# Performance work log

Hardware: AMD Instinct MI355X
Metric: run time of the kernel (lower is better)

The kernel has to match this reference:

```python
"""Two-layer YOCO-style hybrid streaming-encoder trunk.

Layer 0 (self part): RMSNorm -> differential attention (two softmax maps per head,
learned lambda, per-head RMS sub-norm) with a shared T5 relative-position bias and a
block-causal chunk mask -> residual; RMSNorm -> squared-ReLU MLP -> residual.
Shared K/V: RMSNorm of the residual stream after the last mixer-A layer (including
its MLP) -> keys, values and per-head forget-gate cumulative log-decay, computed once.
Layer 1 (cross part): RMSNorm -> own query projection -> forgetting attention over the
shared K/V (logit[t,s] += c[t] - c[s], frame-causal s <= t) -> residual; RMSNorm ->
squared-ReLU MLP -> residual. Final RMSNorm.

Input x: (BATCH, SEQ, D_MODEL) float32. Output: (BATCH, SEQ, D_MODEL).
"""
import math
import jax, jax.numpy as jnp
from jax import lax

D_MODEL = 2048
BATCH = 2
SEQ = 16384
DEPTH = 2

CHUNK = 64
Q_BLOCK = 128
N_A_LAYERS = DEPTH // 2
N_B_LAYERS = DEPTH - N_A_LAYERS
HEAD_DIM = 128
DIFF_HEADS = D_MODEL // (2 * HEAD_DIM)
DIFF_VDIM = 2 * HEAD_DIM
FOX_HEADS = D_MODEL // HEAD_DIM
D_FF = 4 * D_MODEL
REL_BUCKETS = 32
REL_MAX_DIST = 128
NORM_EPS = 1e-6
SUBLN_EPS = 1e-5
NEG = -1e30


def rmsnorm(x, g, eps=NORM_EPS):
    xf = x.astype(jnp.float32)
    y = xf * lax.rsqrt(jnp.mean(xf * xf, axis=-1, keepdims=True) + eps)
    return (y * g.astype(jnp.float32)).astype(x.dtype)


def t5_bucket(rel):
    """Bidirectional T5 bucket of rel = key_pos - query_pos (int32)."""
    half = REL_BUCKETS // 2
    max_exact = half // 2
    ret = jnp.where(rel > 0, half, 0)
    n = jnp.abs(rel)
    nf = jnp.maximum(n, 1).astype(jnp.float32)
    large = max_exact + (jnp.log(nf / max_exact) / math.log(REL_MAX_DIST / max_exact)
                         * (half - max_exact)).astype(jnp.int32)
    large = jnp.minimum(large, half - 1)
    return ret + jnp.where(n < max_exact, n, large)


def diff_attention(h, w_qkv, lq1, lk1, lq2, lk2, subln_g, rel_table, lambda_init):
    """Differential attention with T5 bias and block-causal chunk mask.
    h: (B,S,D) normalised input. Returns per-head normalised outputs (B,S,D)."""
    B, S, _ = h.shape
    nb = S // Q_BLOCK
    q, k, v = jnp.split(h @ w_qkv, 3, axis=-1)
    q = q.reshape(B, nb, Q_BLOCK, DIFF_HEADS, 2, HEAD_DIM).transpose(1, 0, 3, 4, 2, 5)
    k = k.reshape(B, S, DIFF_HEADS, 2, HEAD_DIM).transpose(0, 2, 3, 1, 4)
    v = v.reshape(B, S, DIFF_HEADS, DIFF_VDIM).transpose(0, 2, 1, 3)
    f32 = jnp.float32
    lam = (jnp.exp(jnp.sum(lq1.astype(f32) * lk1.astype(f32)))
           - jnp.exp(jnp.sum(lq2.astype(f32) * lk2.astype(f32))) + lambda_init)
    key_pos = jnp.arange(S, dtype=jnp.int32)
    scale = HEAD_DIM ** -0.5

    def block(args):
        qi, bi = args
        q_pos = bi * Q_BLOCK + jnp.arange(Q_BLOCK, dtype=jnp.int32)
        s = jnp.einsum('bhcqd,bhckd->bhcqk', qi, k).astype(f32) * scale
        rel = key_pos[None, :] - q_pos[:, None]
        bias = jnp.transpose(rel_table[t5_bucket(rel)], (2, 0, 1)).astype(f32)
        mask = (key_pos[None, :] // CHUNK) <= (q_pos[:, None] // CHUNK)
        s = jnp.where(mask, s + bias[None, :, None], NEG)
        p = jax.nn.softmax(s, axis=-1)
        a = p[:, :, 0] - lam * p[:, :, 1]
        return jnp.einsum('bhqk,bhkv->bhqv', a.astype(v.dtype), v)

    o = lax.map(block, (q, jnp.arange(nb, dtype=jnp.int32)))
    o = rmsnorm(o, subln_g, SUBLN_EPS) * (1.0 - lambda_init)
    return o.transpose(1, 0, 3, 2, 4).reshape(B, S, D_MODEL)


def shared_kv(h, g, w_k, w_v, w_f, b_f):
    """Shared keys/values/cumulative log-forget from the residual stream."""
    B, S, _ = h.shape
    hn = rmsnorm(h, g)
    k = (hn @ w_k).reshape(B, S, FOX_HEADS, HEAD_DIM).transpose(0, 2, 1, 3)
    v = (hn @ w_v).reshape(B, S, FOX_HEADS, HEAD_DIM).transpose(0, 2, 1, 3)
    log_f = jax.nn.log_sigmoid((hn @ w_f + b_f).astype(jnp.float32))
    c = jnp.cumsum(log_f, axis=1).transpose(0, 2, 1)
    return k, v, c


def forgetting_attention(h, w_q, k, v, c):
    """FoX attention: softmax(q.k/sqrt(d) + c[t] - c[s]) over s <= t."""
    B, S, _ = h.shape
    nb = S // Q_BLOCK
    q = (h @ w_q).reshape(B, nb, Q_BLOCK, FOX_HEADS, HEAD_DIM).transpose(1, 0, 3, 2, 4)
    cq = c.reshape(B, FOX_HEADS, nb, Q_BLOCK).transpose(2, 0, 1, 3)
    key_pos = jnp.arange(S, dtype=jnp.int32)
    scale = HEAD_DIM ** -0.5

    def block(args):
        qi, ci, bi = args
        q_pos = bi * Q_BLOCK + jnp.arange(Q_BLOCK, dtype=jnp.int32)
        s = jnp.einsum('bhqd,bhkd->bhqk', qi, k).astype(jnp.float32) * scale
        mask = key_pos[None, :] <= q_pos[:, None]
        s = jnp.where(mask, s + ci[..., None] - c[:, :, None, :], NEG)
        p = jax.nn.softmax(s, axis=-1)
        return jnp.einsum('bhqk,bhkd->bhqd', p.astype(v.dtype), v)

    o = lax.map(block, (q, cq, jnp.arange(nb, dtype=jnp.int32)))
    return o.transpose(1, 0, 3, 2, 4).reshape(B, S, D_MODEL)


def sq_relu_mlp(h, w_in, w_out):
    return jnp.square(jax.nn.relu(h @ w_in)) @ w_out


def setup_inputs(seed: int = 0) -> dict:
    key = jax.random.key(seed)
    ks = jax.random.split(key, 24)
    D = D_MODEL
    nrm = jax.random.normal
    f32 = jnp.float32
    return {
        "x": nrm(ks[0], (BATCH, SEQ, D), f32),
        "rel_bias_table": 0.5 * nrm(ks[1], (REL_BUCKETS, DIFF_HEADS), f32),
        "attn_norm_g": 1.0 + 0.02 * nrm(ks[2], (DEPTH, D), f32),
        "mlp_norm_g": 1.0 + 0.02 * nrm(ks[3], (DEPTH, D), f32),
        "w_qkv_a": nrm(ks[4], (N_A_LAYERS, D, 3 * D), f32) * D ** -0.5,
        "lam_q1": 0.1 * nrm(ks[5], (N_A_LAYERS, HEAD_DIM), f32),
        "lam_k1": 0.1 * nrm(ks[6], (N_A_LAYERS, HEAD_DIM), f32),
        "lam_q2": 0.1 * nrm(ks[7], (N_A_LAYERS, HEAD_DIM), f32),
        "lam_k2": 0.1 * nrm(ks[8], (N_A_LAYERS, HEAD_DIM), f32),
        "subln_g": 1.0 + 0.02 * nrm(ks[9], (N_A_LAYERS, DIFF_VDIM), f32),
        "w_o_a": nrm(ks[10], (N_A_LAYERS, D, D), f32) * D ** -0.5,
        "kv_norm_g": 1.0 + 0.02 * nrm(ks[11], (D,), f32),
        "w_k_b": nrm(ks[12], (D, D), f32) * D ** -0.5,
        "w_v_b": nrm(ks[13], (D, D), f32) * D ** -0.5,
        "w_f_b": nrm(ks[14], (D, FOX_HEADS), f32) * D ** -0.5,
        "b_f_b": 2.0 + 0.1 * nrm(ks[15], (FOX_HEADS,), f32),
        "w_q_b": nrm(ks[16], (N_B_LAYERS, D, D), f32) * D ** -0.5,
        "w_o_b": nrm(ks[17], (N_B_LAYERS, D, D), f32) * D ** -0.5,
        "w_mlp_in": nrm(ks[18], (DEPTH, D, D_FF), f32) * D ** -0.5,
        "w_mlp_out": nrm(ks[19], (DEPTH, D_FF, D), f32) * D_FF ** -0.5,
        "final_norm_g": 1.0 + 0.02 * nrm(ks[20], (D,), f32),
    }


def reference(x, rel_bias_table, attn_norm_g, mlp_norm_g, w_qkv_a, lam_q1, lam_k1,
              lam_q2, lam_k2, subln_g, w_o_a, kv_norm_g, w_k_b, w_v_b, w_f_b, b_f_b,
              w_q_b, w_o_b, w_mlp_in, w_mlp_out, final_norm_g):
    h = x
    k_sh = v_sh = c_sh = None
    for layer in range(DEPTH):
        hn = rmsnorm(h, attn_norm_g[layer])
        if layer < N_A_LAYERS:
            i = layer
            lambda_init = 0.8 - 0.6 * math.exp(-0.3 * layer)
            o = diff_attention(hn, w_qkv_a[i], lam_q1[i], lam_k1[i], lam_q2[i], lam_k2[i],
                               subln_g[i], rel_bias_table, lambda_init)
            h = h + o @ w_o_a[i]
        else:
            j = layer - N_A_LAYERS
            if j == 0:
                k_sh, v_sh, c_sh = shared_kv(h, kv_norm_g, w_k_b, w_v_b, w_f_b, b_f_b)
            o = forgetting_attention(hn, w_q_b[j], k_sh, v_sh, c_sh)
            h = h + o @ w_o_b[j]
        hn = rmsnorm(h, mlp_norm_g[layer])
        h = h + sq_relu_mlp(hn, w_mlp_in[layer], w_mlp_out[layer])
    return rmsnorm(h, final_norm_g)
```

## Files before the change

kernel.hip:

```cpp
#include <hip/hip_runtime.h>
#include <hip/hip_cooperative_groups.h>
#include <cstdio>
#include <cstdint>
namespace cg = cooperative_groups;
namespace pg8 {
#define PG8_LAS __attribute__((address_space(3)))
typedef unsigned short bf16_t;
typedef short bf16x8 __attribute__((ext_vector_type(8)));
typedef float f32x4 __attribute__((ext_vector_type(4)));
typedef unsigned u32x4 __attribute__((ext_vector_type(4)));
constexpr int BM = 256, BK = 64, HALF = 128, HTB = HALF * BK * 2  , STAGE_BYTES = 8 * HTB, NXCD = 8, WGM = 8;

__host__ __device__ __forceinline__ int lds_byte(int r, int c) { const int st = (r >> 4) * 2 + (c >> 5), rr = r & 15, cc = c & 31, ob = rr * 64 + cc * 2; return st * 1024 + (ob ^ (((ob >> 9) & 1) << 5)); }
__host__ __device__ __forceinline__ void stage_rc(int b, int& R, int& C) { const int st = b / 1024, sb = b % 1024, swz = sb ^ (((sb >> 9) & 1) << 5); R = (st >> 1) * 16 + swz / 64; C = (st & 1) * 32 + (swz % 64) / 2; }
__host__ __device__ __forceinline__ int perm32(int rho) { const int n = rho >> 4, i = rho & 15; return 8 * (i >> 2) + 4 * n + (i & 3); }

struct Unit { int pm, pn; };
struct Gemm { const bf16_t* A; const bf16_t* Bt; int M, N, K; };

struct StaticOrder {
    int nM, nN, nwg, G, c;
    __host__ __device__ void init(int M, int N, int G_, int c_) { nM = M / BM; nN = N / BM; nwg = nM * nN; G = G_; c = c_; }
    __host__ __device__ bool next(int i, Unit& u) const {
        const long L = (long)i * G + c; if (L >= nwg) return false;
// ... 121 lines not shown
            PG8_LDB(B1, 1, 1); PG8_STAGE(PG8_SB(1, 0), b3, voffB);
            PG8_BAR; PG8_WAIT_L(0); PG8_MMA(0, 1, At, B1); PG8_BAR;
            PG8_LDA(At, 1, 1); PG8_STAGE(PG8_SA(1, 0), a3, voffA);
            PG8_BAR; PG8_WAIT_L(0); PG8_MMA(1, 0, At, B0); PG8_BAR; PG8_SCHED;
            PG8_STAGE(PG8_SB(1, 1), b3 + hstep, voffB);
            PG8_WAIT_V(6); PG8_BAR; PG8_MMA(1, 1, At, B1); PG8_BAR;
            }
        }
        if constexpr (ALIGN_EPI) { if (wr == 0) PG8_BAR; }
        if constexpr (!Epi::AFTER_DRAIN) { E(acc, cur, wr, wc, fr, fq); S.done(cur); }
        if (!has_next) break;
#pragma unroll
        for (int a = 0; a < 2; ++a)
#pragma unroll
            for (int b = 0; b < 2; ++b)
#pragma unroll
                for (int m = 0; m < 4; ++m)
#pragma unroll
                    for (int n = 0; n < 2; ++n) acc[a][b][m][n] = (f32x4){0.f, 0.f, 0.f, 0.f};
        cur = nxt; cA = nA; cB = nB; ++ui;
        if constexpr (ALIGN_EPI) { if (wr == 1) PG8_BAR; }
    }
    PG8_WAIT_V(0);
    if constexpr (!ALIGN_EPI) { if (wr == 0) PG8_BAR; }
    PG8_BAR;
    if constexpr (Epi::AFTER_DRAIN) { E.fused(acc, cur, wr, wc, fr, fq, lds, wid, lane); S.done(cur); }
#undef PG8_SA
#undef PG8_SB
#undef PG8_STAGE
#undef PG8_LDA
#undef PG8_LDB
#undef PG8_MMA
#undef PG8_WAIT_V
#undef PG8_WAIT_L
#undef PG8_BAR
#undef PG8_SCHED
}
}
#ifndef PG8_SP2
#define PG8_SP2 true
#endif
#ifndef PG8_ALIGN
#define PG8_ALIGN true
#endif
namespace att {
typedef unsigned short bf16;
typedef short bf16x8 __attribute__((ext_vector_type(8)));
typedef short s16x4 __attribute__((ext_vector_type(4)));
typedef float f32x16 __attribute__((ext_vector_type(16)));
typedef float f32x4 __attribute__((ext_vector_type(4)));
typedef unsigned u32x4 __attribute__((ext_vector_type(4)));
constexpr int D = 128, NW = 8, QBLK = 32, KVBLK = 64, QB = NW * QBLK, LDQ = 6144, LDO = 2048;
constexpr float SCALE = 0.08838834764831845f, THR = 8.f;
constexpr int SHM_V = KVBLK * D * 2, SHM_K = KVBLK * 272;
constexpr int OFF_WS = 2 * SHM_V + 2 * SHM_K, OFF_CL = OFF_WS + NW * 64 * 4, OFF_TB = OFF_CL + 512, LDS_BYTES = OFF_TB + 8192;
#define KROW 272
#define KSWZ(row, colB) ((row) * KROW + (colB))
#define SBAR() __builtin_amdgcn_sched_barrier(0)
__device__ __forceinline__ int v_st(int k, int c) { const int kk = (k & ~0xC) | ((k & 4) << 1) | ((k & 8) >> 1); return ((kk >> 3) * 4 + (c >> 5)) * 512 + ((kk & 7) * 32 + (c & 31)) * 2; }
__device__ __forceinline__ int v_rd_base(int lane) { return ((lane & 3) << 3) | (((lane >> 2) & 3) << 6) | (((lane >> 4) & 1) << 5) | (((lane >> 5) & 1) << 8); }
constexpr int v_rd_off(int d0, int ks, int half) { return d0 * 512 + ks * 4096 + half * 2048; }
__device__ __forceinline__ int crow(int r, int hi) { return (r & 3) + 8 * (r >> 2) + 4 * hi; }
__device__ __forceinline__ unsigned cvtpk(float lo, float hi) { unsigned r; asm volatile("v_cvt_pk_bf16_f32 %0, %1, %2" : "=v"(r) : "v"(lo), "v"(hi)); return r; }
__device__ __forceinline__ void mask_tile(f32x16& p0, f32x16& p1, int dq, unsigned W) {
    const float NEG = -__builtin_inff();
#pragma unroll
    for (int r = 0; r < 16; ++r) { const int c = (r & 3) + 8 * (r >> 2);
        if ((unsigned)(dq - c) >= W) p0[r] = NEG;
        if ((unsigned)(dq - c - 32) >= W) p1[r] = NEG; }
}
__device__ __forceinline__ void add_bias(f32x16& p0, f32x16& p1, const float* tb, int relbase) {
    const float* t = tb + relbase;
#pragma unroll
    for (int r = 0; r < 16; ++r) { const int c = (r & 3) + 8 * (r >> 2); p0[r] += t[c]; p1[r] += t[c + 32]; }
}
__device__ __forceinline__ void partialSM(f32x16& p0, f32x16& p1, float& m_reg, float& mn, float& alpha) {
    float pmax = p0[0]; for (int r = 1; r < 16; ++r) pmax = fmaxf(pmax, p0[r]); for (int r = 0; r < 16; ++r) pmax = fmaxf(pmax, p1[r]);
    { auto rr = __builtin_amdgcn_permlane32_swap(__float_as_uint(pmax), __float_as_uint(pmax), false, false);
      pmax = fmaxf(__uint_as_float(rr[0]), __uint_as_float(rr[1])); }
    constexpr float C2 = 1.4426950408889634f * SCALE;
    if (__builtin_expect(__all((pmax - m_reg) * SCALE <= THR), 1)) { mn = m_reg; alpha = 1.f; }
    else { mn = fmaxf(m_reg, pmax); alpha = __builtin_amdgcn_exp2f((m_reg - mn) * C2); m_reg = mn; }
    const float mnL = -mn * C2;
    for (int r = 0; r < 16; ++r) p0[r] = fmaf(p0[r], C2, mnL); for (int r = 0; r < 16; ++r) p1[r] = fmaf(p1[r], C2, mnL);
    for (int r = 0; r < 16; ++r) p0[r] = __builtin_amdgcn_exp2f(p0[r]);
}
__device__ __forceinline__ void finishSM(f32x16& p0, f32x16& p1, float alpha, float& l_reg, bf16x8& pa0, bf16x8& pa1, bf16x8& pa2, bf16x8& pa3) {
    for (int r = 0; r < 16; ++r) p1[r] = __builtin_amdgcn_exp2f(p1[r]);
    float ps = 0; for (int r = 0; r < 16; ++r) ps += p0[r]; for (int r = 0; r < 16; ++r) ps += p1[r];
    { auto rr = __builtin_amdgcn_permlane32_swap(__float_as_uint(ps), __float_as_uint(ps), false, false);
      ps = __uint_as_float(rr[0]) + __uint_as_float(rr[1]); }
    l_reg = l_reg * alpha + ps;
#define PK4(P, B_, OUT) do { unsigned a0 = cvtpk(P[B_+0], P[B_+1]), a1 = cvtpk(P[B_+2], P[B_+3]);                          \
        unsigned b0 = cvtpk(P[B_+4], P[B_+5]), b1 = cvtpk(P[B_+6], P[B_+7]);                                             \
        auto r0 = __builtin_amdgcn_permlane32_swap(a0, b0, false, false); auto r1 = __builtin_amdgcn_permlane32_swap(a1, b1, false, false); \
        u32x4 w = {r0[0], r1[0], r0[1], r1[1]}; OUT = *reinterpret_cast<bf16x8*>(&w); } while (0)
    PK4(p0, 0, pa0); PK4(p0, 8, pa1); PK4(p1, 0, pa2); PK4(p1, 8, pa3);
#undef PK4
}
template <int KB, bool SK, int MODE>
__device__ __forceinline__ void qkt(f32x16& p0, f32x16& p1, const char* lds, int r32, int hi, const bf16x8* qr, bool act) {
    if (SK && !act) { const float NEG = -__builtin_inff();
#pragma unroll
        for (int r = 0; r < 16; ++r) { p0[r] = NEG; p1[r] = NEG; } return; }
    if (MODE == 1) { const float* cl = (const float*)(lds + OFF_CL) + KB * 64 + 4 * hi;
#pragma unroll
        for (int g = 0; g < 4; ++g) { const f32x4 a = *(const f32x4*)(cl + 8 * g), b = *(const f32x4*)(cl + 32 + 8 * g);
            p0[4 * g] = a[0]; p0[4 * g + 1] = a[1]; p0[4 * g + 2] = a[2]; p0[4 * g + 3] = a[3];
            p1[4 * g] = b[0]; p1[4 * g + 1] = b[1]; p1[4 * g + 2] = b[2]; p1[4 * g + 3] = b[3]; } }
    else { p0 = f32x16{}; p1 = f32x16{}; }
    const char* K_lds = lds + 2 * SHM_V;
    const char* kb0 = K_lds + KB * SHM_K + KSWZ(r32, hi * 16);
#pragma unroll
    for (int d0 = 0; d0 < 8; ++d0) { const char* a = kb0 + d0 * 32;
        bf16x8 b0 = *reinterpret_cast<const bf16x8*>(a);
        bf16x8 b1 = *reinterpret_cast<const bf16x8*>(a + 32 * KROW);
        p0 = __builtin_amdgcn_mfma_f32_32x32x16_bf16(b0, qr[d0], p0, 0, 0, 0);
        p1 = __builtin_amdgcn_mfma_f32_32x32x16_bf16(b1, qr[d0], p1, 0, 0, 0); }
}
template <int VB, bool SK>
__device__ __forceinline__ void pv_tile(f32x16* o, int vb0, bf16x8 pa0, bf16x8 pa1, bf16x8 pa2, bf16x8 pa3, bool act) {
    if (SK && !act) return;
#define TRRD(dst, off) asm volatile("ds_read_b64_tr_b16 %0, %1 offset:%2" : "=&v"(dst) : "v"(vb0), "i"(off) : "memory")
#define PV_D0(d0) do { s16x4 l0, l1, l2, l3, h0, h1, h2, h3; constexpr int b_ = VB * SHM_V + v_rd_off(d0, 0, 0); \
        TRRD(l0, b_); TRRD(h0, b_ + 2048); TRRD(l1, b_ + 4096); TRRD(h1, b_ + 6144); TRRD(l2, b_ + 8192); TRRD(h2, b_ + 10240); TRRD(l3, b_ + 12288); TRRD(h3, b_ + 14336); \
        asm volatile("s_waitcnt lgkmcnt(0)" ::: "memory"); SBAR(); \
        o[d0] = __builtin_amdgcn_mfma_f32_32x32x16_bf16(pa0, (bf16x8){l0[0], l0[1], l0[2], l0[3], h0[0], h0[1], h0[2], h0[3]}, o[d0], 0, 0, 0);   \
        o[d0] = __builtin_amdgcn_mfma_f32_32x32x16_bf16(pa1, (bf16x8){l1[0], l1[1], l1[2], l1[3], h1[0], h1[1], h1[2], h1[3]}, o[d0], 0, 0, 0);   \
        o[d0] = __builtin_amdgcn_mfma_f32_32x32x16_bf16(pa2, (bf16x8){l2[0], l2[1], l2[2], l2[3], h2[0], h2[1], h2[2], h2[3]}, o[d0], 0, 0, 0);   \
        o[d0] = __builtin_amdgcn_mfma_f32_32x32x16_bf16(pa3, (bf16x8){l3[0], l3[1], l3[2], l3[3], h3[0], h3[1], h3[2], h3[3]}, o[d0], 0, 0, 0); } while (0)
    PV_D0(0); PV_D0(1); PV_D0(2); PV_D0(3);
#undef PV_D0
#undef TRRD
}
struct BlockRef { const bf16* Q; const bf16* K; const bf16* V; bf16* O; const float* CB; int P0, jlo, h; };
struct Seam { bf16x8 qr[8]; bf16x8 st_v0, st_v1, st_k0, st_k1; };
#define LD8(p) (*reinterpret_cast<const bf16x8*>(p))
#define ROWQ(p, k0, rr) ((p) + (size_t)((k0) + (rr)) * LDQ + sc)
#define VMW() asm volatile("s_waitcnt vmcnt(0)" ::: "memory")
#define VMWN(n) asm volatile("s_waitcnt vmcnt(%0)" :: "i"(n) : "memory")
#define SLOAD_H(R, k0, bf) do { const char* kb__ = (const char*)(R).K + (size_t)(k0) * (LDQ * 2); const char* vb__ = (const char*)(R).V + (size_t)(k0) * (LDQ * 2); \
                         S.st_v0 = LD8(vb__ + vo0); S.st_v1 = LD8(vb__ + vo1); S.st_k0 = LD8(kb__ + vo0); S.st_k1 = LD8(kb__ + vo1);  \
                         if (MODE == 1) { if (wid == 0) __builtin_amdgcn_global_load_lds((const unsigned*)((const char*)((R).CB + (k0)) + lane4), (__attribute__((address_space(3))) unsigned*)(lds + OFF_CL + (bf) * 256), 4, 0, 0); } } while (0)
#define SWRITE_HK(bf) do { *(bf16x8*)(K_lds + (bf) * SHM_K + kws) = S.st_k0; *(bf16x8*)(K_lds + (bf) * SHM_K + kws + 32 * KROW) = S.st_k1; } while (0)
#define SWRITE_HV(bf) do { *(bf16x8*)(V_lds + (bf) * SHM_V + vst0) = S.st_v0; *(bf16x8*)(V_lds + (bf) * SHM_V + vst1) = S.st_v1; } while (0)
#define SWRITE_H(bf) do { SWRITE_HV(bf); SWRITE_HK(bf); } while (0)
template <int MODE>
__device__ __forceinline__ void attn_prime(const BlockRef& cur, char* lds, Seam& S) {
    int tid = threadIdx.x; asm volatile("" : "+v"(tid));
    const int wid = __builtin_amdgcn_readfirstlane(tid >> 6), lane = tid & 63, r32 = lane & 31, hi = lane >> 5;
    const int sr = tid >> 4, sc = (tid & 15) * 8, kws = KSWZ(sr, sc * 2); char* K_lds = lds + 2 * SHM_V;
    const int kb0 = cur.jlo * KVBLK;
    const unsigned vo0 = (unsigned)((sr * LDQ + sc) * 2), vo1 = vo0 + 32u * LDQ * 2u, lane4 = (unsigned)lane * 4u, qo = (unsigned)(((wid * QBLK + r32) * LDQ + hi * 8) * 2);
#pragma unroll
    for (int d0 = 0; d0 < 8; ++d0) S.qr[d0] = LD8((const char*)cur.Q + qo + d0 * 32);
    SLOAD_H(cur, kb0, 0); VMW(); SWRITE_HK(0);
    __syncthreads();
}
template <int MODE>
__device__ __forceinline__ void attn_block(const BlockRef& cur, const BlockRef& nxt, char* lds, Seam& S) {
    constexpr bool SK = (MODE == 0);
    int tid = threadIdx.x; asm volatile("" : "+v"(tid));
    const int wid = __builtin_amdgcn_readfirstlane(tid >> 6), lane = tid & 63, r32 = lane & 31, hi = lane >> 5;
    const int j_lo = cur.jlo, j_hi = cur.P0 / KVBLK + QB / KVBLK;
    const int NT = j_hi - j_lo;
    const int kbn = nxt.jlo * KVBLK;
    const int qlo = cur.P0 + wid * QBLK, qm = qlo + r32 - 4 * hi;
    char* V_lds = lds; char* K_lds = lds + 2 * SHM_V;
    float* ws = (float*)(lds + OFF_WS) + wid * 64; float* li_l = ws, * al_l = ws + 32;
    const float* tbh = (const float*)(lds + OFF_TB) + cur.h * 256;
    float m_reg = -1e30f, l_reg = 0; f32x16 o[4] = {};
    const int sr = tid >> 4, sc = (tid & 15) * 8, vst0 = v_st(sr, sc), vst1 = v_st(32 + sr, sc), kws = KSWZ(sr, sc * 2);
    const int vb0 = (int)(uintptr_t)V_lds + v_rd_base(lane);
    const unsigned vo0 = (unsigned)((sr * LDQ + sc) * 2), vo1 = vo0 + 32u * LDQ * 2u, lane4 = (unsigned)lane * 4u, qo = (unsigned)(((wid * QBLK + r32) * LDQ + hi * 8) * 2);
#define RESC(a) do { if (__any((a) < 1.f)) { if (hi == 0) al_l[r32] = (a); asm volatile("s_waitcnt lgkmcnt(0)" ::: "memory");              \
                     for (int d_ = 0; d_ < 4; ++d_) for (int r = 0; r < 16; ++r) o[d_][r] *= al_l[crow(r, hi)]; } } while (0)
#define KBASE(t) ((j_lo + (t)) * KVBLK)
#define ACT(t) (MODE == 0 ? (KBASE(t) <= qlo) : true)
#define MASKT(P0_, P1_, t) do { const int kb_ = KBASE(t);                                                                              \
        if (MODE == 1) { if (kb_ + KVBLK - 1 > qlo) mask_tile(P0_, P1_, qm - kb_, 0x40000000u); }                                       \
        else { if (kb_ <= qlo && kb_ + KVBLK - 1 - qlo >= -90) add_bias(P0_, P1_, tbh, kb_ - qm + 192); } } while (0)
    constexpr int NQL = 8;
#define SEAM_K0() do { VMWN(NQL); SWRITE_HK(0); SBAR(); } while (0)
    f32x16 pA0, pA1, pB0, pB1; float mnA, mnB, alA, alB; bf16x8 pa0, pa1, pa2, pa3;
    SWRITE_HV(0); SBAR();
    if (NT > 1) { SLOAD_H(cur, KBASE(1), 1); }
    SBAR(); qkt<0, SK, MODE>(pA0, pA1, lds, r32, hi, S.qr, ACT(0));
    MASKT(pA0, pA1, 0); partialSM(pA0, pA1, m_reg, mnA, alA);
    if (NT > 1) { VMW(); SWRITE_H(1); }
    __syncthreads();
#define HALF_STEP(PL, PX0, PX1, mnX, alX, PY0, PY1, alY, t, KB, VB, SB) do {                                                  \
        SBAR(); qkt<KB, (SK && !(PL)), MODE>(PX0, PX1, lds, r32, hi, S.qr, ACT(t));                                           \
        finishSM(PY0, PY1, alY, l_reg, pa0, pa1, pa2, pa3); SBAR();                                                           \
        if ((PL) || (t) + 1 < NT) { SLOAD_H(cur, KBASE((t) + 1), SB); SBAR(); }                                               \
        pv_tile<VB, (SK && !(PL))>(o, vb0, pa0, pa1, pa2, pa3, ACT((t) - 1)); if (!(PL)) MASKT(PX0, PX1, (t)); partialSM(PX0, PX1, m_reg, mnX, alX); \
        __syncthreads();                                                                                                      \
        if ((PL) || (t) + 1 < NT) { VMW(); SWRITE_H(SB); }                                                                    \
        RESC(alX); __syncthreads(); } while (0)
    int t = 1;
    { const int NH = NT - (MODE == 0 ? 6 : 4);
      for (; t + 1 < NH; t += 2) {
        HALF_STEP(true, pB0, pB1, mnB, alB, pA0, pA1, alA, t, 1, 0, 0);
        HALF_STEP(true, pA0, pA1, mnA, alA, pB0, pB1, alB, t + 1, 0, 1, 1);
      } }
    for (; t + 1 < NT; t += 2) {
        HALF_STEP(false, pB0, pB1, mnB, alB, pA0, pA1, alA, t, 1, 0, 0);
        HALF_STEP(false, pA0, pA1, mnA, alA, pB0, pB1, alB, t + 1, 0, 1, 1);
    }
    const bool even = (NT & 1) == 0;
    if (even) { SBAR(); qkt<1, SK, MODE>(pB0, pB1, lds, r32, hi, S.qr, ACT(NT - 1)); SBAR(); }
    SLOAD_H(nxt, kbn, 0); SBAR();
#pragma unroll
    for (int d0 = 0; d0 < 8; ++d0) S.qr[d0] = LD8((const char*)nxt.Q + qo + d0 * 32);
    SBAR();
    finishSM(pA0, pA1, alA, l_reg, pa0, pa1, pa2, pa3); SBAR();
    pv_tile<0, SK>(o, vb0, pa0, pa1, pa2, pa3, ACT(even ? NT - 2 : NT - 1));
    if (even) { MASKT(pB0, pB1, NT - 1); partialSM(pB0, pB1, m_reg, mnB, alB); __syncthreads(); RESC(alB);
        finishSM(pB0, pB1, alB, l_reg, pa0, pa1, pa2, pa3); SBAR(); pv_tile<1, SK>(o, vb0, pa0, pa1, pa2, pa3, ACT(NT - 1)); }
    SBAR(); SEAM_K0();
    if (hi == 0) li_l[r32] = l_reg; asm volatile("s_waitcnt lgkmcnt(0)" ::: "memory");
    float rli[16];
#pragma unroll
    for (int r = 0; r < 16; ++r) rli[r] = __builtin_amdgcn_rcpf(li_l[crow(r, hi)]);
    char* Ow = (char*)cur.O; const unsigned oo = (unsigned)(((wid * QBLK + 4 * hi) * LDO + r32) * 2);
#pragma unroll
    for (int r = 0; r < 16; ++r) { const unsigned orow = (unsigned)(((r & 3) + 8 * (r >> 2)) * LDO * 2);
#pragma unroll
        for (int d0 = 0; d0 < 4; ++d0) { const float v = o[d0][r] * rli[r];
            const float vn = __shfl_xor(v, 1);
            if ((r32 & 1) == 0) *(unsigned*)(Ow + (oo + orow + d0 * 64)) = cvtpk(v, vn); } }
    __syncthreads();
#undef RESC
#undef KBASE
#undef ACT
#undef MASKT
#undef SEAM_K0
#undef HALF_STEP
}
#undef ROWQ
#undef VMW
#undef VMWN
#undef SLOAD_H
#undef SWRITE_HK
#undef SWRITE_HV
#undef SWRITE_H
#undef LD8
#undef SBAR
#undef KSWZ
#undef KROW
}
#define GAS __attribute__((address_space(1)))
#define LAS __attribute__((address_space(3)))
typedef unsigned short bf16;
typedef unsigned v4u __attribute__((ext_vector_type(4)));
typedef unsigned v2u __attribute__((ext_vector_type(2)));
typedef float f32x4 __attribute__((ext_vector_type(4)));
constexpr int NWAVES = 8;
constexpr int BATCH = 2, SEQ = 16384, DM = 2048, TOK = BATCH * SEQ, FF = 8192, NQKV = 6144, NQKV1 = 6400, FH = 16;
constexpr float NORM_EPS = 1e-6f, SUBLN_EPS = 1e-5f, LAMBDA_INIT = 0.2f;
constexpr size_t MiB = 1u << 20;
constexpr size_t WS_F = 0, WS_CB = 2 * MiB;
constexpr size_t WS_WQKV0 = 4 * MiB, WS_WOA = 28 * MiB, WS_WMI0 = 36 * MiB, WS_WMO0 = 68 * MiB, WS_WQKV1 = 100 * MiB, WS_WOB = 126 * MiB, WS_WMI1 = 134 * MiB, WS_WMO1 = 166 * MiB;
constexpr size_t WS_NRM = 198 * MiB;
constexpr size_t WS_RS = 198 * MiB + 65536;
constexpr size_t WS_BAR = 199 * MiB;
constexpr size_t WS_HB = 712 * MiB;
constexpr size_t WS_QKV = 200 * MiB;
constexpr size_t WS_OC = 584 * MiB;
constexpr size_t WS_HID = 200 * MiB;
constexpr size_t WS_XN = 840 * MiB;
constexpr size_t WS_END = 968 * MiB;
constexpr int LDS_BYTES = 147456;

__device__ __forceinline__ unsigned char* launder_p(unsigned char* p) { asm volatile("" : "+s"(p)); return p; }
__device__ __forceinline__ unsigned f2bf(float f) { unsigned u = __builtin_bit_cast(unsigned, f); return (u + 0x7fffu + ((u >> 16) & 1u)) >> 16; }
__device__ __forceinline__ unsigned pk2(float lo, float hi) { return f2bf(lo) | (f2bf(hi) << 16); }
__device__ __forceinline__ float bf2f(unsigned short b) { return __builtin_bit_cast(float, (unsigned)b << 16); }
__device__ __forceinline__ float wave_sum(float v) {
#pragma unroll
    for (int o = 1; o < 64; o <<= 1) v += __shfl_xor(v, o);
    return v;
}
__device__ __forceinline__ void transpose_item(const float* W, int K, int N, bf16* WT, int row_off, const float* g, LAS float* scr, int item, int lane) {
    const int nblk = N / 32, kb = item / nblk, nb = item % nblk, k0 = 64 * kb, n0 = 32 * nb;
#pragma unroll 8
    for (int i = 0; i < 32; ++i) { const int kk = 2 * i + (lane >> 5); float v = W[(size_t)(k0 + kk) * N + n0 + (lane & 31)]; if (g) v *= g[k0 + kk]; scr[kk * 33 + (lane & 31)] = v; }
    asm volatile("s_waitcnt lgkmcnt(0)" ::: "memory");
    const int c = lane & 7;
#pragma unroll
    for (int j = 0; j < 4; ++j) { const int n = (lane >> 3) + 8 * j; const LAS float* s = scr + (8 * c) * 33 + n;
        v4u o; o.x = pk2(s[0 * 33], s[1 * 33]); o.y = pk2(s[2 * 33], s[3 * 33]); o.z = pk2(s[4 * 33], s[5 * 33]); o.w = pk2(s[6 * 33], s[7 * 33]);
        *(v4u*)(WT + (size_t)(row_off + n0 + n) * K + k0 + 8 * c) = o; }
    asm volatile("s_waitcnt lgkmcnt(0)" ::: "memory");
}
__device__ __forceinline__ void norm_row_to_bf16(const float* xrow, bf16* orow, int lane) {
    const f32x4* xr = (const f32x4*)xrow + lane;
    f32x4 v[8]; float s = 0.f;
#pragma unroll
    for (int j = 0; j < 8; ++j) { v[j] = xr[64 * j]; s += (v[j].x * v[j].x + v[j].y * v[j].y) + (v[j].z * v[j].z + v[j].w * v[j].w); }
    const float rstd = 1.f / sqrtf(wave_sum(s) * (1.f / DM) + NORM_EPS);
    v2u* o8 = (v2u*)orow + lane;
#pragma unroll
// ... 125 lines not shown
        const unsigned gen = old / nloc;
        if (old + 1u == (gen + 1u) * nloc) {
            __builtin_amdgcn_fence(__ATOMIC_RELEASE, "agent");
            asm volatile("s_waitcnt vmcnt(0)" ::: "memory");
            const unsigned og = xb_add(&bar[XB_TOP], 1u);
            const unsigned tg = og / nx;
            if (og + 1u == (tg + 1u) * nx) xb_add(&bar[XB_TOPGEN], 1u);
            else XB_SPIN(xb_ld(&bar[XB_TOPGEN]) == tg, bar);
            __builtin_amdgcn_fence(__ATOMIC_ACQUIRE, "agent");
            xb_add(&bar[XB_XGEN(b.x)], 1u);
            asm volatile("s_waitcnt vmcnt(0)" ::: "memory");
        } else {
            XB_SPIN(xb_ld(&bar[XB_XGEN(b.x)]) == gen, bar);
            __builtin_amdgcn_fence(__ATOMIC_ACQUIRE, "agent");
            asm volatile("s_waitcnt vmcnt(0)" ::: "memory");
        }
    }
    __syncthreads();
}

struct Args { const float* in[21]; float* out; unsigned char* ws; };
template <int MODE> __device__ __forceinline__ bool attn_item(int i, int G, int bx, int& s, int& x) {
    constexpr int NS = MODE == 0 ? 64 : 32;
    if ((G & 7) == 0) { const int xcd = bx & 7, k = bx >> 3, kpx = G >> 3; const int idx = k + i * kpx; if (idx >= (NS / 8) * 32) return false; s = (idx >> 5) * 8 + xcd; x = idx & 31; return true; }
    const int L = bx + i * G; if (L >= NS * 32) return false; s = L >> 5; x = L & 31; return true;
}
template <int MODE> __device__ __forceinline__ att::BlockRef attn_ref(int s, int qb, int jlo, const bf16* QKV, bf16* Obuf, const float* CB) {
    att::BlockRef r; r.P0 = qb * 256; r.jlo = jlo;
    if (MODE == 0) { const int xcd = s & 7, sl = s >> 3, vh = sl & 1, c = (sl >> 1) & 1, bh = xcd * 2 + ((sl >> 2) & 1), b = bh >> 3, h = bh & 7;
        const bf16* base = QKV + (size_t)b * SEQ * NQKV;
        r.Q = base + (size_t)r.P0 * NQKV + h * 256 + c * 128; r.K = base + 2048 + h * 256 + c * 128; r.V = base + 4096 + h * 256 + vh * 128;
        r.O = Obuf + (size_t)c * TOK * DM + ((size_t)b * SEQ + r.P0) * DM + h * 256 + vh * 128; r.CB = nullptr; r.h = h; }
    else { const int b = s >> 4, h = s & 15; const bf16* base = QKV + (size_t)b * SEQ * NQKV;
        r.Q = base + (size_t)r.P0 * NQKV + h * 128; r.K = base + 2048 + h * 128; r.V = base + 4096 + h * 128;
        r.O = Obuf + ((size_t)b * SEQ + r.P0) * DM + h * 128; r.CB = CB + (size_t)s * SEQ; r.h = 0; }
    return r;
}
template <int MODE> __device__ __forceinline__ void attn_phase(char* lds, const bf16* QKV, bf16* Obuf, const float* CB, const unsigned* NRM, int G, int bx) {
    int* jt = (int*)(lds + att::OFF_TB);
    if (MODE == 1) {
        int tid = threadIdx.x; asm volatile("" : "+v"(tid)); const int w = __builtin_amdgcn_readfirstlane(tid >> 6), lane = tid & 63;
        if (tid < 64) jt[tid] = 0;
        __syncthreads();
        for (int e = w; e < 64; e += 8) { int s, x; if (!attn_item<MODE>(e >> 1, G, bx, s, x)) break;
            const int qb = (e & 1) ? 63 - x : x, jmax = qb * 4; const float* cb = CB + (size_t)s * SEQ;
            const float qn = sqrtf(__uint_as_float(NRM[s * 2])) * 1.01f, kn = sqrtf(__uint_as_float(NRM[s * 2 + 1])) * 1.01f;
            const float thr = cb[qb * 256] - 110.f * 11.313708498984761f - 2.f * qn * kn;
            int need = 0;
            for (int j0 = jmax - 1; j0 >= 0; j0 -= 64) { const int j = j0 - lane; const bool c = (j >= 0) && (cb[(j >= 0 ? j : 0) * 64 + 63] >= thr);
                const unsigned long long m = __ballot(c); const int n = __builtin_popcountll(m); need += n; if (n < 64) break; }
            if (lane == 0) jt[e] = jmax - need; }
        __syncthreads();
    }
    int i = 0, pass = 0, s = 0, x = 0;
    if (!attn_item<MODE>(0, G, bx, s, x)) return;
    att::BlockRef cur = attn_ref<MODE>(s, x, (MODE == 1) ? jt[0] : 0, QKV, Obuf, CB);
    att::Seam S;
    att::attn_prime<MODE>(cur, lds, S);
    for (;;) {
        int sn = s, xn = x, in = i, passn = pass + 1; bool last = false;
        if (pass == 1) { passn = 0; in = i + 1; if (!attn_item<MODE>(in, G, bx, sn, xn)) last = true; }
        const int jl = (MODE == 1 && in < 32) ? jt[in * 2 + passn] : 0;
        const att::BlockRef nxt = last ? cur : attn_ref<MODE>(sn, passn ? 63 - xn : xn, jl, QKV, Obuf, CB);
        att::attn_block<MODE>(cur, nxt, lds, S);
        if (last) break;
        cur = nxt; s = sn; x = xn; i = in; pass = passn;
    }
}

__global__ void __launch_bounds__(NWAVES * 64, 2) yoco_fwd(Args args) {
    extern __shared__ __attribute__((aligned(16))) unsigned char lds[];
    cg::grid_group grid = cg::this_grid();
    LAS unsigned char* ldsl = (LAS unsigned char*)lds;
    const int G = gridDim.x, bx = blockIdx.x, NGW = G * NWAVES;
    int tid, lane, wave, gw;
#define FRESH() do { tid = threadIdx.x; asm volatile("" : "+v"(tid)); lane = tid & 63; wave = __builtin_amdgcn_readfirstlane(tid >> 6); gw = bx * NWAVES + wave; } while (0)
    FRESH();
#define WSP(T, off) ((T*)(launder_p(args.ws) + (off)))
#define Wqkv0 WSP(bf16, WS_WQKV0)
#define Woa WSP(bf16, WS_WOA)
#define Wmi0 WSP(bf16, WS_WMI0)
#define Wmo0 WSP(bf16, WS_WMO0)
#define Wqkv1 WSP(bf16, WS_WQKV1)
#define Wob WSP(bf16, WS_WOB)
#define Wmi1 WSP(bf16, WS_WMI1)
#define Wmo1 WSP(bf16, WS_WMO1)
#define QKV WSP(bf16, WS_QKV)
#define OC WSP(bf16, WS_OC)
#define HID WSP(bf16, WS_HID)
#define XN WSP(bf16, WS_XN)
#define Fb WSP(float, WS_F)
#define CB WSP(float, WS_CB)
#define NRM WSP(unsigned, WS_NRM)
#define RS WSP(float, WS_RS)
#define HB WSP(bf16, WS_HB)
#define out ((float*)launder_p((unsigned char*)args.out))
#define XIN ((const float*)launder_p((unsigned char*)args.in[0]))
    volatile LAS unsigned* xst = (volatile LAS unsigned*)(ldsl + LDS_BYTES - 64);
    if (tid < 2) xst[tid] = 0u;
    __syncthreads();
    const XcdBarrier xbar = xcd_barrier_post(WSP(unsigned, WS_BAR), xst);

    {
        LAS float* scr = (LAS float*)(ldsl + wave * 16384);
        bf16* const wqkv1 = Wqkv1;
        const float* ag = args.in[2]; const float* mg = args.in[3]; const float* kg = args.in[11];
        constexpr int I_QKV = (DM / 64) * (NQKV / 32), I_DD = (DM / 64) * (DM / 32), I_MI = (DM / 64) * (FF / 32), I_MO = (FF / 64) * (DM / 32);
        constexpr int NITEMS = I_QKV + 5 * I_DD + 2 * I_MI + 2 * I_MO;
        for (int it = gw; it < NITEMS; it += NGW) {
            int r = it;
            if (r < I_QKV) { transpose_item(args.in[4], DM, NQKV, Wqkv0, 0, ag, scr, r, lane); continue; } r -= I_QKV;
            if (r < I_DD) { transpose_item(args.in[10], DM, DM, Woa, 0, nullptr, scr, r, lane); continue; } r -= I_DD;
            if (r < I_DD) { transpose_item(args.in[16], DM, DM, wqkv1, 0, ag + DM, scr, r, lane); continue; } r -= I_DD;
            if (r < I_DD) { transpose_item(args.in[12], DM, DM, wqkv1, DM, kg, scr, r, lane); continue; } r -= I_DD;
            if (r < I_DD) { transpose_item(args.in[13], DM, DM, wqkv1, 2 * DM, kg, scr, r, lane); continue; } r -= I_DD;
            if (r < I_DD) { transpose_item(args.in[17], DM, DM, Wob, 0, nullptr, scr, r, lane); continue; } r -= I_DD;
            if (r < I_MI) { transpose_item(args.in[18], DM, FF, Wmi0, 0, mg, scr, r, lane); continue; } r -= I_MI;
            if (r < I_MI) { transpose_item(args.in[18] + (size_t)DM * FF, DM, FF, Wmi1, 0, mg + DM, scr, r, lane); continue; } r -= I_MI;
            if (r < I_MO) { transpose_item(args.in[19], FF, DM, Wmo0, 0, nullptr, scr, r, lane); continue; } r -= I_MO;
            transpose_item(args.in[19] + (size_t)FF * DM, FF, DM, Wmo1, 0, nullptr, scr, r, lane);
// ... 71 lines not shown
```

Measured before the change: 11.90 ms.

## Replace register-staged K/V loads with triple-buffered direct global-to-LDS DMA in attention

The attention block now streams K and V tiles straight into LDS with global_load_lds_dwordx4 instead of loading into registers and then writing to LDS. It uses three rotating slots, with K prefetched two tiles ahead and V one tile ahead. The K layout changes from padded rows to an XOR swizzle, and the cross-block seam prefetch of the next block's Q/K is dropped for a simpler per-block loop. The aim is to cut VGPR pressure, LDS write instructions and barrier count per step. In exchange it uses more LDS and loses the overlap between consecutive blocks.

```diff
diff --git a/kernel.hip b/kernel.hip
--- a/kernel.hip
+++ b/kernel.hip
@@ -197,10 +197,9 @@
 typedef unsigned u32x4 __attribute__((ext_vector_type(4)));
 constexpr int D = 128, NW = 8, QBLK = 32, KVBLK = 64, QB = NW * QBLK, LDQ = 6144, LDO = 2048;
 constexpr float SCALE = 0.08838834764831845f, THR = 8.f;
-constexpr int SHM_V = KVBLK * D * 2, SHM_K = KVBLK * 272;
-constexpr int OFF_WS = 2 * SHM_V + 2 * SHM_K, OFF_CL = OFF_WS + NW * 64 * 4, OFF_TB = OFF_CL + 512, LDS_BYTES = OFF_TB + 8192;
-#define KROW 272
-#define KSWZ(row, colB) ((row) * KROW + (colB))
+constexpr int SHM_V = KVBLK * D * 2, SHM_K = KVBLK * D * 2, NSLOT = 3;
+constexpr int OFF_V = 0, OFF_K = NSLOT * SHM_V, OFF_WS = OFF_K + NSLOT * SHM_K, OFF_CL = OFF_WS + NW * 64 * 4, OFF_TB = OFF_CL + NSLOT * 256, LDS_BYTES = OFF_TB + 8192;
+#define KSWZ(row, colB) ((row) * 256 + ((colB) ^ (((row) & 7) << 4)))
 #define SBAR() __builtin_amdgcn_sched_barrier(0)
 __device__ __forceinline__ int v_st(int k, int c) { const int kk = (k & ~0xC) | ((k & 4) << 1) | ((k & 8) >> 1); return ((kk >> 3) * 4 + (c >> 5)) * 512 + ((kk & 7) * 32 + (c & 31)) * 2; }
 __device__ __forceinline__ int v_rd_base(int lane) { return ((lane & 3) << 3) | (((lane >> 2) & 3) << 6) | (((lane >> 4) & 1) << 5) | (((lane >> 5) & 1) << 8); }
@@ -243,31 +242,33 @@
     PK4(p0, 0, pa0); PK4(p0, 8, pa1); PK4(p1, 0, pa2); PK4(p1, 8, pa3);
 #undef PK4
 }
-template <int KB, bool SK, int MODE>
-__device__ __forceinline__ void qkt(f32x16& p0, f32x16& p1, const char* lds, int r32, int hi, const bf16x8* qr, bool act) {
+template <bool SK, int MODE>
+__device__ __forceinline__ void qkt(f32x16& p0, f32x16& p1, const char* lds, int kslot  , int cslot  , int r32, int hi, const bf16x8* qr, bool act) {
     if (SK && !act) { const float NEG = -__builtin_inff();
 #pragma unroll
         for (int r = 0; r < 16; ++r) { p0[r] = NEG; p1[r] = NEG; } return; }
-    if (MODE == 1) { const float* cl = (const float*)(lds + OFF_CL) + KB * 64 + 4 * hi;
+    if (MODE == 1) { const float* cl = (const float*)(lds + OFF_CL) + cslot + 4 * hi;
 #pragma unroll
         for (int g = 0; g < 4; ++g) { const f32x4 a = *(const f32x4*)(cl + 8 * g), b = *(const f32x4*)(cl + 32 + 8 * g);
             p0[4 * g] = a[0]; p0[4 * g + 1] = a[1]; p0[4 * g + 2] = a[2]; p0[4 * g + 3] = a[3];
             p1[4 * g] = b[0]; p1[4 * g + 1] = b[1]; p1[4 * g + 2] = b[2]; p1[4 * g + 3] = b[3]; } }
     else { p0 = f32x16{}; p1 = f32x16{}; }
-    const char* K_lds = lds + 2 * SHM_V;
-    const char* kb0 = K_lds + KB * SHM_K + KSWZ(r32, hi * 16);
-#pragma unroll
-    for (int d0 = 0; d0 < 8; ++d0) { const char* a = kb0 + d0 * 32;
+    const char* K_lds = lds + OFF_K + kslot;
+    const char* kb[4];
+#pragma unroll
+    for (int dd = 0; dd < 4; ++dd) kb[dd] = K_lds + KSWZ(r32, (dd * 16 + hi * 8) * 2);
+#pragma unroll
+    for (int d0 = 0; d0 < 8; ++d0) { const char* a = kb[d0 & 3] + (d0 >> 2) * 128;
         bf16x8 b0 = *reinterpret_cast<const bf16x8*>(a);
-        bf16x8 b1 = *reinterpret_cast<const bf16x8*>(a + 32 * KROW);
+        bf16x8 b1 = *reinterpret_cast<const bf16x8*>(a + 32 * 256);
         p0 = __builtin_amdgcn_mfma_f32_32x32x16_bf16(b0, qr[d0], p0, 0, 0, 0);
         p1 = __builtin_amdgcn_mfma_f32_32x32x16_bf16(b1, qr[d0], p1, 0, 0, 0); }
 }
-template <int VB, bool SK>
-__device__ __forceinline__ void pv_tile(f32x16* o, int vb0, bf16x8 pa0, bf16x8 pa1, bf16x8 pa2, bf16x8 pa3, bool act) {
+template <bool SK>
+__device__ __forceinline__ void pv_tile(f32x16* o, int vb0  , bf16x8 pa0, bf16x8 pa1, bf16x8 pa2, bf16x8 pa3, bool act) {
     if (SK && !act) return;
 #define TRRD(dst, off) asm volatile("ds_read_b64_tr_b16 %0, %1 offset:%2" : "=&v"(dst) : "v"(vb0), "i"(off) : "memory")
-#define PV_D0(d0) do { s16x4 l0, l1, l2, l3, h0, h1, h2, h3; constexpr int b_ = VB * SHM_V + v_rd_off(d0, 0, 0); \
+#define PV_D0(d0) do { s16x4 l0, l1, l2, l3, h0, h1, h2, h3; constexpr int b_ = v_rd_off(d0, 0, 0); \
         TRRD(l0, b_); TRRD(h0, b_ + 2048); TRRD(l1, b_ + 4096); TRRD(h1, b_ + 6144); TRRD(l2, b_ + 8192); TRRD(h2, b_ + 10240); TRRD(l3, b_ + 12288); TRRD(h3, b_ + 14336); \
         asm volatile("s_waitcnt lgkmcnt(0)" ::: "memory"); SBAR(); \
         o[d0] = __builtin_amdgcn_mfma_f32_32x32x16_bf16(pa0, (bf16x8){l0[0], l0[1], l0[2], l0[3], h0[0], h0[1], h0[2], h0[3]}, o[d0], 0, 0, 0);   \
@@ -279,45 +280,35 @@
 #undef TRRD
 }
 struct BlockRef { const bf16* Q; const bf16* K; const bf16* V; bf16* O; const float* CB; int P0, jlo, h; };
-struct Seam { bf16x8 qr[8]; bf16x8 st_v0, st_v1, st_k0, st_k1; };
+__device__ __forceinline__ void glds16(const void* sbase, unsigned voff, unsigned lds_dst) { unsigned keep;
+    asm volatile("s_mov_b32 %0, m0\n\ts_mov_b32 m0, %3\n\ts_nop 0\n\tglobal_load_lds_dwordx4 %1, %2\n\ts_mov_b32 m0, %0" : "=&s"(keep) : "v"(voff), "s"(sbase), "s"(lds_dst) : "memory"); }
+__device__ __forceinline__ void glds4(const void* sbase, unsigned voff, unsigned lds_dst) { unsigned keep;
+    asm volatile("s_mov_b32 %0, m0\n\ts_mov_b32 m0, %3\n\ts_nop 0\n\tglobal_load_lds_dword %1, %2\n\ts_mov_b32 m0, %0" : "=&s"(keep) : "v"(voff), "s"(sbase), "s"(lds_dst) : "memory"); }
+#define WAIT_BAR(N) asm volatile("s_waitcnt vmcnt(" #N ") lgkmcnt(0)\n\ts_barrier" ::: "memory")
 #define LD8(p) (*reinterpret_cast<const bf16x8*>(p))
-#define ROWQ(p, k0, rr) ((p) + (size_t)((k0) + (rr)) * LDQ + sc)
-#define VMW() asm volatile("s_waitcnt vmcnt(0)" ::: "memory")
-#define VMWN(n) asm volatile("s_waitcnt vmcnt(%0)" :: "i"(n) : "memory")
-#define SLOAD_H(R, k0, bf) do { const char* kb__ = (const char*)(R).K + (size_t)(k0) * (LDQ * 2); const char* vb__ = (const char*)(R).V + (size_t)(k0) * (LDQ * 2); \
-                         S.st_v0 = LD8(vb__ + vo0); S.st_v1 = LD8(vb__ + vo1); S.st_k0 = LD8(kb__ + vo0); S.st_k1 = LD8(kb__ + vo1);  \
-                         if (MODE == 1) { if (wid == 0) __builtin_amdgcn_global_load_lds((const unsigned*)((const char*)((R).CB + (k0)) + lane4), (__attribute__((address_space(3))) unsigned*)(lds + OFF_CL + (bf) * 256), 4, 0, 0); } } while (0)
-#define SWRITE_HK(bf) do { *(bf16x8*)(K_lds + (bf) * SHM_K + kws) = S.st_k0; *(bf16x8*)(K_lds + (bf) * SHM_K + kws + 32 * KROW) = S.st_k1; } while (0)
-#define SWRITE_HV(bf) do { *(bf16x8*)(V_lds + (bf) * SHM_V + vst0) = S.st_v0; *(bf16x8*)(V_lds + (bf) * SHM_V + vst1) = S.st_v1; } while (0)
-#define SWRITE_H(bf) do { SWRITE_HV(bf); SWRITE_HK(bf); } while (0)
 template <int MODE>
-__device__ __forceinline__ void attn_prime(const BlockRef& cur, char* lds, Seam& S) {
+__device__ __forceinline__ void attn_block(const BlockRef& cur, char* lds) {
+    constexpr bool SK = (MODE == 0);
+    constexpr int NDMA = (MODE == 1) ? 5 : 4;
     int tid = threadIdx.x; asm volatile("" : "+v"(tid));
     const int wid = __builtin_amdgcn_readfirstlane(tid >> 6), lane = tid & 63, r32 = lane & 31, hi = lane >> 5;
-    const int sr = tid >> 4, sc = (tid & 15) * 8, kws = KSWZ(sr, sc * 2); char* K_lds = lds + 2 * SHM_V;
-    const int kb0 = cur.jlo * KVBLK;
-    const unsigned vo0 = (unsigned)((sr * LDQ + sc) * 2), vo1 = vo0 + 32u * LDQ * 2u, lane4 = (unsigned)lane * 4u, qo = (unsigned)(((wid * QBLK + r32) * LDQ + hi * 8) * 2);
-#pragma unroll
-    for (int d0 = 0; d0 < 8; ++d0) S.qr[d0] = LD8((const char*)cur.Q + qo + d0 * 32);
-    SLOAD_H(cur, kb0, 0); VMW(); SWRITE_HK(0);
-    __syncthreads();
-}
-template <int MODE>
-__device__ __forceinline__ void attn_block(const BlockRef& cur, const BlockRef& nxt, char* lds, Seam& S) {
-    constexpr bool SK = (MODE == 0);
-    int tid = threadIdx.x; asm volatile("" : "+v"(tid));
-    const int wid = __builtin_amdgcn_readfirstlane(tid >> 6), lane = tid & 63, r32 = lane & 31, hi = lane >> 5;
-    const int j_lo = cur.jlo, j_hi = cur.P0 / KVBLK + QB / KVBLK;
-    const int NT = j_hi - j_lo;
-    const int kbn = nxt.jlo * KVBLK;
+    const int j_lo = cur.jlo, NT = cur.P0 / KVBLK + QB / KVBLK - j_lo;
     const int qlo = cur.P0 + wid * QBLK, qm = qlo + r32 - 4 * hi;
-    char* V_lds = lds; char* K_lds = lds + 2 * SHM_V;
     float* ws = (float*)(lds + OFF_WS) + wid * 64; float* li_l = ws, * al_l = ws + 32;
     const float* tbh = (const float*)(lds + OFF_TB) + cur.h * 256;
     float m_reg = -1e30f, l_reg = 0; f32x16 o[4] = {};
-    const int sr = tid >> 4, sc = (tid & 15) * 8, vst0 = v_st(sr, sc), vst1 = v_st(32 + sr, sc), kws = KSWZ(sr, sc * 2);
-    const int vb0 = (int)(uintptr_t)V_lds + v_rd_base(lane);
-    const unsigned vo0 = (unsigned)((sr * LDQ + sc) * 2), vo1 = vo0 + 32u * LDQ * 2u, lane4 = (unsigned)lane * 4u, qo = (unsigned)(((wid * QBLK + r32) * LDQ + hi * 8) * 2);
+    const unsigned lds0 = (unsigned)(uintptr_t)lds;
+    const int vb0 = (int)lds0 + OFF_V + v_rd_base(lane);
+    unsigned koff0, koff1, voff0, voff1;
+    { const int pc = wid * 2; int row = pc * 4 + (lane >> 4), c = (lane & 15) ^ (row & 7); koff0 = (unsigned)((row * LDQ + c * 8) * 2);
+      row += 4; c = (lane & 15) ^ (row & 7); koff1 = (unsigned)((row * LDQ + c * 8) * 2);
+      int st = 2 * pc + (lane >> 5), kk = ((st >> 2) << 3) | ((lane & 31) >> 2), k = (kk & ~0xC) | ((kk & 4) << 1) | ((kk & 8) >> 1); voff0 = (unsigned)((k * LDQ + (st & 3) * 32 + (lane & 3) * 8) * 2);
+      st += 2; kk = ((st >> 2) << 3) | ((lane & 31) >> 2); k = (kk & ~0xC) | ((kk & 4) << 1) | ((kk & 8) >> 1); voff1 = (unsigned)((k * LDQ + (st & 3) * 32 + (lane & 3) * 8) * 2); }
+    const unsigned kdst = lds0 + OFF_K + wid * 2048, vdst = lds0 + OFF_V + wid * 2048, cdst = lds0 + OFF_CL, lane4 = (unsigned)lane * 4u;
+#define TILEB(t) ((size_t)(j_lo + (t)) * (KVBLK * LDQ * 2))
+#define DMA_K(t, slot) do { const char* g_ = (const char*)cur.K + TILEB(t); glds16(g_, koff0, kdst + (slot)); glds16(g_, koff1, kdst + (slot) + 1024); \
+                            if (MODE == 1) glds4(cur.CB + (size_t)(j_lo + (t)) * KVBLK, lane4, cdst + ((slot) >> 6)); } while (0)
+#define DMA_V(t, slot) do { const char* g_ = (const char*)cur.V + TILEB(t); glds16(g_, voff0, vdst + (slot)); glds16(g_, voff1, vdst + (slot) + 1024); } while (0)
 #define RESC(a) do { if (__any((a) < 1.f)) { if (hi == 0) al_l[r32] = (a); asm volatile("s_waitcnt lgkmcnt(0)" ::: "memory");              \
                      for (int d_ = 0; d_ < 4; ++d_) for (int r = 0; r < 16; ++r) o[d_][r] *= al_l[crow(r, hi)]; } } while (0)
 #define KBASE(t) ((j_lo + (t)) * KVBLK)
@@ -325,44 +316,45 @@
 #define MASKT(P0_, P1_, t) do { const int kb_ = KBASE(t);                                                                              \
         if (MODE == 1) { if (kb_ + KVBLK - 1 > qlo) mask_tile(P0_, P1_, qm - kb_, 0x40000000u); }                                       \
         else { if (kb_ <= qlo && kb_ + KVBLK - 1 - qlo >= -90) add_bias(P0_, P1_, tbh, kb_ - qm + 192); } } while (0)
-    constexpr int NQL = 8;
-#define SEAM_K0() do { VMWN(NQL); SWRITE_HK(0); SBAR(); } while (0)
+    DMA_K(0, 0); DMA_V(0, 0); DMA_K(1, SHM_K);
+    bf16x8 qr[8];
+    { const unsigned qo = (unsigned)(((wid * QBLK + r32) * LDQ + hi * 8) * 2);
+#pragma unroll
+      for (int d0 = 0; d0 < 8; ++d0) qr[d0] = LD8((const char*)cur.Q + qo + d0 * 32); }
+    WAIT_BAR(0);
+    int sl_prev = 2 * SHM_K, sl_cur = 0, sl_nxt = SHM_K;
+#define ROT() do { const int t_ = sl_prev; sl_prev = sl_cur; sl_cur = sl_nxt; sl_nxt = t_; } while (0)
     f32x16 pA0, pA1, pB0, pB1; float mnA, mnB, alA, alB; bf16x8 pa0, pa1, pa2, pa3;
-    SWRITE_HV(0); SBAR();
-    if (NT > 1) { SLOAD_H(cur, KBASE(1), 1); }
-    SBAR(); qkt<0, SK, MODE>(pA0, pA1, lds, r32, hi, S.qr, ACT(0));
+    DMA_K(2, sl_prev); DMA_V(1, sl_nxt);
+    SBAR(); qkt<SK, MODE>(pA0, pA1, lds, sl_cur, sl_cur >> 8, r32, hi, qr, ACT(0));
     MASKT(pA0, pA1, 0); partialSM(pA0, pA1, m_reg, mnA, alA);
-    if (NT > 1) { VMW(); SWRITE_H(1); }
-    __syncthreads();
-#define HALF_STEP(PL, PX0, PX1, mnX, alX, PY0, PY1, alY, t, KB, VB, SB) do {                                                  \
-        SBAR(); qkt<KB, (SK && !(PL)), MODE>(PX0, PX1, lds, r32, hi, S.qr, ACT(t));                                           \
-        finishSM(PY0, PY1, alY, l_reg, pa0, pa1, pa2, pa3); SBAR();                                                           \
-        if ((PL) || (t) + 1 < NT) { SLOAD_H(cur, KBASE((t) + 1), SB); SBAR(); }                                               \
-        pv_tile<VB, (SK && !(PL))>(o, vb0, pa0, pa1, pa2, pa3, ACT((t) - 1)); if (!(PL)) MASKT(PX0, PX1, (t)); partialSM(PX0, PX1, m_reg, mnX, alX); \
-        __syncthreads();                                                                                                      \
-        if ((PL) || (t) + 1 < NT) { VMW(); SWRITE_H(SB); }                                                                    \
-        RESC(alX); __syncthreads(); } while (0)
-    int t = 1;
-    { const int NH = NT - (MODE == 0 ? 6 : 4);
-      for (; t + 1 < NH; t += 2) {
-        HALF_STEP(true, pB0, pB1, mnB, alB, pA0, pA1, alA, t, 1, 0, 0);
-        HALF_STEP(true, pA0, pA1, mnA, alA, pB0, pB1, alB, t + 1, 0, 1, 1);
+    if (2 < NT) { if (MODE == 1) WAIT_BAR(5); else WAIT_BAR(4); } else WAIT_BAR(0);
+    ROT();
+#define STEP(PL, PX0, PX1, mnX, alX, PY0, PY1, alY, s) do {                                                                    \
+        if ((PL) || (s) + 2 < NT) DMA_K((s) + 2, sl_prev);                                                                     \
+        if ((PL) || (s) + 1 < NT) DMA_V((s) + 1, sl_nxt);                                                                      \
+        SBAR(); qkt<(SK && !(PL)), MODE>(PX0, PX1, lds, sl_cur, sl_cur >> 8, r32, hi, qr, ACT(s));                             \
+        finishSM(PY0, PY1, alY, l_reg, pa0, pa1, pa2, pa3); SBAR();                                                            \
+        pv_tile<(SK && !(PL))>(o, vb0 + sl_prev, pa0, pa1, pa2, pa3, ACT((s) - 1)); if (!(PL)) MASKT(PX0, PX1, (s)); partialSM(PX0, PX1, m_reg, mnX, alX); \
+        RESC(alX);                                                                                                             \
+        if ((PL) || (s) + 2 < NT) { if (MODE == 1) WAIT_BAR(5); else WAIT_BAR(4); } else WAIT_BAR(0);                          \
+        ROT(); } while (0)
+    int s = 1;
+    { const int NH = NT - (MODE == 0 ? 6 : 4) - 2;
+      for (; s + 1 < NH; s += 2) {
+        STEP(true, pB0, pB1, mnB, alB, pA0, pA1, alA, s);
+        STEP(true, pA0, pA1, mnA, alA, pB0, pB1, alB, s + 1);
       } }
-    for (; t + 1 < NT; t += 2) {
-        HALF_STEP(false, pB0, pB1, mnB, alB, pA0, pA1, alA, t, 1, 0, 0);
-        HALF_STEP(false, pA0, pA1, mnA, alA, pB0, pB1, alB, t + 1, 0, 1, 1);
-    }
-    const bool even = (NT & 1) == 0;
-    if (even) { SBAR(); qkt<1, SK, MODE>(pB0, pB1, lds, r32, hi, S.qr, ACT(NT - 1)); SBAR(); }
-    SLOAD_H(nxt, kbn, 0); SBAR();
-#pragma unroll
-    for (int d0 = 0; d0 < 8; ++d0) S.qr[d0] = LD8((const char*)nxt.Q + qo + d0 * 32);
-    SBAR();
-    finishSM(pA0, pA1, alA, l_reg, pa0, pa1, pa2, pa3); SBAR();
-    pv_tile<0, SK>(o, vb0, pa0, pa1, pa2, pa3, ACT(even ? NT - 2 : NT - 1));
-    if (even) { MASKT(pB0, pB1, NT - 1); partialSM(pB0, pB1, m_reg, mnB, alB); __syncthreads(); RESC(alB);
-        finishSM(pB0, pB1, alB, l_reg, pa0, pa1, pa2, pa3); SBAR(); pv_tile<1, SK>(o, vb0, pa0, pa1, pa2, pa3, ACT(NT - 1)); }
-    SBAR(); SEAM_K0();
+    for (; s + 1 < NT; s += 2) {
+        STEP(false, pB0, pB1, mnB, alB, pA0, pA1, alA, s);
+        STEP(false, pA0, pA1, mnA, alA, pB0, pB1, alB, s + 1);
+    }
+    if (s < NT) {
+        STEP(false, pB0, pB1, mnB, alB, pA0, pA1, alA, s);
+        finishSM(pB0, pB1, alB, l_reg, pa0, pa1, pa2, pa3); SBAR(); pv_tile<SK>(o, vb0 + sl_prev, pa0, pa1, pa2, pa3, ACT(NT - 1));
+    } else {
+        finishSM(pA0, pA1, alA, l_reg, pa0, pa1, pa2, pa3); SBAR(); pv_tile<SK>(o, vb0 + sl_prev, pa0, pa1, pa2, pa3, ACT(NT - 1));
+    }
     if (hi == 0) li_l[r32] = l_reg; asm volatile("s_waitcnt lgkmcnt(0)" ::: "memory");
     float rli[16];
 #pragma unroll
@@ -374,25 +366,21 @@
         for (int d0 = 0; d0 < 4; ++d0) { const float v = o[d0][r] * rli[r];
             const float vn = __shfl_xor(v, 1);
             if ((r32 & 1) == 0) *(unsigned*)(Ow + (oo + orow + d0 * 64)) = cvtpk(v, vn); } }
-    __syncthreads();
+    asm volatile("s_waitcnt lgkmcnt(0)\n\ts_barrier" ::: "memory");
+#undef TILEB
+#undef DMA_K
+#undef DMA_V
 #undef RESC
 #undef KBASE
 #undef ACT
 #undef MASKT
-#undef SEAM_K0
-#undef HALF_STEP
-}
-#undef ROWQ
-#undef VMW
-#undef VMWN
-#undef SLOAD_H
-#undef SWRITE_HK
-#undef SWRITE_HV
-#undef SWRITE_H
+#undef ROT
+#undef STEP
+}
+#undef WAIT_BAR
 #undef LD8
 #undef SBAR
 #undef KSWZ
-#undef KROW
 }
 #define GAS __attribute__((address_space(1)))
 #define LAS __attribute__((address_space(3)))
@@ -624,20 +612,11 @@
             if (lane == 0) jt[e] = jmax - need; }
         __syncthreads();
     }
-    int i = 0, pass = 0, s = 0, x = 0;
-    if (!attn_item<MODE>(0, G, bx, s, x)) return;
-    att::BlockRef cur = attn_ref<MODE>(s, x, (MODE == 1) ? jt[0] : 0, QKV, Obuf, CB);
-    att::Seam S;
-    att::attn_prime<MODE>(cur, lds, S);
-    for (;;) {
-        int sn = s, xn = x, in = i, passn = pass + 1; bool last = false;
-        if (pass == 1) { passn = 0; in = i + 1; if (!attn_item<MODE>(in, G, bx, sn, xn)) last = true; }
-        const int jl = (MODE == 1 && in < 32) ? jt[in * 2 + passn] : 0;
-        const att::BlockRef nxt = last ? cur : attn_ref<MODE>(sn, passn ? 63 - xn : xn, jl, QKV, Obuf, CB);
-        att::attn_block<MODE>(cur, nxt, lds, S);
-        if (last) break;
-        cur = nxt; s = sn; x = xn; i = in; pass = passn;
-    }
+    for (int i = 0; ; ++i) { int s, x; if (!attn_item<MODE>(i, G, bx, s, x)) break;
+        for (int pass = 0; pass < 2; ++pass) {
+            const int jl = (MODE == 1 && i < 32) ? jt[i * 2 + pass] : 0;
+            const att::BlockRef cur = attn_ref<MODE>(s, pass ? 63 - x : x, jl, QKV, Obuf, CB);
+            att::attn_block<MODE>(cur, lds); } }
 }
 
 __global__ void __launch_bounds__(NWAVES * 64, 2) yoco_fwd(Args args) {
```

After: 11.69 ms. About the same (-1.8%).
